# Performance work log

Measured on AMD Instinct MI355X. Metric: run time of the kernel, lower is better.

Reference implementation:

```python
"""Hybrid streaming-encoder block (one trunk layer).

Hymba-style meta tokens are prepended, then each layer applies a pre-RMSNorm
parallel token-mixing sub-layer with two branches computed from one combined input
projection:
  A) differential attention (Diff-Transformer) with ALiBi and the block-causal chunk mask,
  B) forgetting attention (FoX) with per-head data-dependent forget gates and a per-frame causal mask.
Each branch is projected to D_MODEL, and the two are merged by per-channel sigmoid gates
computed from the normalised input (Griffin-style). One output projection and a residual add
follow. Next comes a pre-RMSNorm SwiGLU FFN with a residual add, then a final RMSNorm.
Meta tokens are dropped at the end.

Input  x: (BATCH, SEQ, D_MODEL) float32
Output  : (BATCH, SEQ, D_MODEL)
"""
import math
import jax, jax.numpy as jnp
from jax import lax
import numpy as np

D_MODEL = 2048
BATCH = 4
SEQ = 8192
DEPTH = 1

CHUNK = 64
N_META = 16
Q_BLOCK = 128
N_DIFF_HEADS = 4
DIFF_HEAD_DIM = 128
DIFF_WIDTH = N_DIFF_HEADS * 2 * DIFF_HEAD_DIM
N_FOX_HEADS = 8
FOX_HEAD_DIM = 128
FOX_WIDTH = N_FOX_HEADS * FOX_HEAD_DIM
D_FF = -(-8 * D_MODEL // (3 * 256)) * 256
RMS_EPS = 1e-6
SUBLN_EPS = 1e-5
SPLIT_SIZES = [DIFF_WIDTH, DIFF_WIDTH, DIFF_WIDTH, FOX_WIDTH, FOX_WIDTH, FOX_WIDTH,
               N_FOX_HEADS, D_MODEL, D_MODEL]
SPLIT_OFFSETS = np.cumsum(SPLIT_SIZES)[:-1].tolist()
N_IN_COLS = int(sum(SPLIT_SIZES))


def _rms_norm(x, g, eps):
    xf = x.astype(jnp.float32)
    y = xf * lax.rsqrt(jnp.mean(xf * xf, axis=-1, keepdims=True) + eps)
    return (y * g.astype(jnp.float32)).astype(x.dtype)


def _chunk_id(pos):
    return jnp.where(pos < N_META, 0, 1 + (pos - N_META) // CHUNK)


def _alibi_slopes(n):
    return jnp.asarray([2.0 ** (-8.0 * (i + 1) / n) for i in range(n)], dtype=jnp.float32)


def _diff_attention(q, k, v, lam, slopes, pos):
    b, l = q.shape[0], q.shape[1]
    n_blk = l // Q_BLOCK
    key_chunk = _chunk_id(pos)
    q_blk = jnp.moveaxis(q.reshape(b, n_blk, Q_BLOCK, N_DIFF_HEADS, 2, DIFF_HEAD_DIM), 1, 0)
    pos_blk = pos.reshape(n_blk, Q_BLOCK)
    scale = DIFF_HEAD_DIM ** -0.5

    def one_block(args):
        qi, pi = args
        s = jnp.einsum("bqhcd,bkhcd->bhcqk", qi, k).astype(jnp.float32) * scale
        dist = jnp.abs(pi[:, None] - pos[None, :]).astype(jnp.float32)
        s = s - slopes[:, None, None, None] * dist
        visible = key_chunk[None, :] <= _chunk_id(pi)[:, None]
        p = jax.nn.softmax(jnp.where(visible, s, -jnp.inf), axis=-1)
        w = p[:, :, 0] - lam * p[:, :, 1]
        return jnp.einsum("bhqk,bkhe->bqhe", w.astype(v.dtype), v)

    o = lax.map(one_block, (q_blk, pos_blk))
    return jnp.moveaxis(o, 0, 1).reshape(b, l, N_DIFF_HEADS, 2 * DIFF_HEAD_DIM)


def _forgetting_attention(q, k, v, log_f, pos):
    b, l = q.shape[0], q.shape[1]
    n_blk = l // Q_BLOCK
    cum = jnp.moveaxis(jnp.cumsum(log_f, axis=1), 2, 1)
    q_blk = jnp.moveaxis(q.reshape(b, n_blk, Q_BLOCK, N_FOX_HEADS, FOX_HEAD_DIM), 1, 0)
    c_blk = jnp.moveaxis(cum.reshape(b, N_FOX_HEADS, n_blk, Q_BLOCK), 2, 0)
    pos_blk = pos.reshape(n_blk, Q_BLOCK)
    scale = FOX_HEAD_DIM ** -0.5

    def one_block(args):
        qi, ci, pi = args
        s = (jnp.einsum("bqhd,bkhd->bhqk", qi, k).astype(jnp.float32) * scale
             + (ci[:, :, :, None] - cum[:, :, None, :]))
        visible = pos[None, :] <= pi[:, None]
        p = jax.nn.softmax(jnp.where(visible, s, -jnp.inf), axis=-1)
        return jnp.einsum("bhqk,bkhd->bqhd", p.astype(v.dtype), v)

    o = lax.map(one_block, (q_blk, c_blk, pos_blk))
    return jnp.moveaxis(o, 0, 1).reshape(b, l, N_FOX_HEADS * FOX_HEAD_DIM)


def _hybrid_layer(h, pos, slopes, lambda_init, g_mix, w_in, lambda_q1, lambda_k1, lambda_q2,
                  lambda_k2, g_subln, b_f, w_branch_a, w_branch_f, w_out, g_ffn, w_gate,
                  w_up, w_down):
    b, l, _ = h.shape
    u = _rms_norm(h, g_mix, RMS_EPS)
    z = u @ w_in
    qa, ka, va, qf, kf, vf, zf, za_gate, zf_gate = jnp.split(z, SPLIT_OFFSETS, axis=-1)

    lam = (jnp.exp(jnp.sum(lambda_q1.astype(jnp.float32) * lambda_k1.astype(jnp.float32)))
           - jnp.exp(jnp.sum(lambda_q2.astype(jnp.float32) * lambda_k2.astype(jnp.float32)))
           + lambda_init)
    oa = _diff_attention(qa.reshape(b, l, N_DIFF_HEADS, 2, DIFF_HEAD_DIM),
                         ka.reshape(b, l, N_DIFF_HEADS, 2, DIFF_HEAD_DIM),
                         va.reshape(b, l, N_DIFF_HEADS, 2 * DIFF_HEAD_DIM),
                         lam, slopes, pos)
    oa = (_rms_norm(oa, g_subln, SUBLN_EPS) * (1.0 - lambda_init)).reshape(b, l, DIFF_WIDTH)

    log_f = jax.nn.log_sigmoid(zf.astype(jnp.float32) + b_f.astype(jnp.float32))
    of = _forgetting_attention(qf.reshape(b, l, N_FOX_HEADS, FOX_HEAD_DIM),
                               kf.reshape(b, l, N_FOX_HEADS, FOX_HEAD_DIM),
                               vf.reshape(b, l, N_FOX_HEADS, FOX_HEAD_DIM),
                               log_f, pos)

    merged = jax.nn.sigmoid(za_gate) * (oa @ w_branch_a) + jax.nn.sigmoid(zf_gate) * (of @ w_branch_f)
    h = h + merged @ w_out

    v2 = _rms_norm(h, g_ffn, RMS_EPS)
    h = h + (jax.nn.silu(v2 @ w_gate) * (v2 @ w_up)) @ w_down
    return h


def setup_inputs(seed: int = 0) -> dict:
    key = jax.random.key(seed)
    ks = jax.random.split(key, 20)
    f32 = jnp.float32

    def nrm(k, shape, scale):
        return jax.random.normal(k, shape, f32) * scale

    return {
        "x": nrm(ks[0], (BATCH, SEQ, D_MODEL), 1.0),
        "meta": nrm(ks[1], (N_META, D_MODEL), 1.0),
        "g_mix": 1.0 + nrm(ks[2], (DEPTH, D_MODEL), 0.02),
        "w_in": nrm(ks[3], (DEPTH, D_MODEL, N_IN_COLS), D_MODEL ** -0.5),
        "lambda_q1": nrm(ks[4], (DEPTH, DIFF_HEAD_DIM), 0.1),
        "lambda_k1": nrm(ks[5], (DEPTH, DIFF_HEAD_DIM), 0.1),
        "lambda_q2": nrm(ks[6], (DEPTH, DIFF_HEAD_DIM), 0.1),
        "lambda_k2": nrm(ks[7], (DEPTH, DIFF_HEAD_DIM), 0.1),
        "g_subln": 1.0 + nrm(ks[8], (DEPTH, 2 * DIFF_HEAD_DIM), 0.02),
        "b_f": jax.random.uniform(ks[9], (DEPTH, N_FOX_HEADS), f32, 1.0, 4.0),
        "w_branch_a": nrm(ks[10], (DEPTH, DIFF_WIDTH, D_MODEL), DIFF_WIDTH ** -0.5),
        "w_branch_f": nrm(ks[11], (DEPTH, FOX_WIDTH, D_MODEL), FOX_WIDTH ** -0.5),
        "w_out": nrm(ks[12], (DEPTH, D_MODEL, D_MODEL), D_MODEL ** -0.5),
        "g_ffn": 1.0 + nrm(ks[13], (DEPTH, D_MODEL), 0.02),
        "w_gate": nrm(ks[14], (DEPTH, D_MODEL, D_FF), D_MODEL ** -0.5),
        "w_up": nrm(ks[15], (DEPTH, D_MODEL, D_FF), D_MODEL ** -0.5),
        "w_down": nrm(ks[16], (DEPTH, D_FF, D_MODEL), D_FF ** -0.5),
        "g_final": 1.0 + nrm(ks[17], (D_MODEL,), 0.02),
    }


def reference(x, meta, g_mix, w_in, lambda_q1, lambda_k1, lambda_q2, lambda_k2, g_subln, b_f,
              w_branch_a, w_branch_f, w_out, g_ffn, w_gate, w_up, w_down, g_final):
    b, s, _ = x.shape
    l_real = s + N_META
    l_pad = -(-l_real // Q_BLOCK) * Q_BLOCK
    h = jnp.concatenate([jnp.broadcast_to(meta[None].astype(x.dtype), (b, N_META, D_MODEL)), x], axis=1)
    h = jnp.pad(h, ((0, 0), (0, l_pad - l_real), (0, 0)))
    pos = jnp.arange(l_pad, dtype=jnp.int32)
    slopes = _alibi_slopes(N_DIFF_HEADS)
    for i in range(DEPTH):
        lambda_init = 0.8 - 0.6 * math.exp(-0.3 * i)
        h = _hybrid_layer(h, pos, slopes, lambda_init, g_mix[i], w_in[i], lambda_q1[i],
                          lambda_k1[i], lambda_q2[i], lambda_k2[i], g_subln[i], b_f[i],
                          w_branch_a[i], w_branch_f[i], w_out[i], g_ffn[i], w_gate[i],
                          w_up[i], w_down[i])
    h = _rms_norm(h, g_final, RMS_EPS)
    return h[:, N_META:N_META + s]
```

## Files before the change

kernel.hip:

```cpp
#include <hip/hip_runtime.h>
#include <hip/hip_cooperative_groups.h>
#include <cstdio>
#include <cstdint>
namespace cg = cooperative_groups;

#ifndef ONE_LAUNCH
#define ONE_LAUNCH 1
#endif

typedef unsigned short bf16_t;
typedef short bf16x8 __attribute__((ext_vector_type(8)));
typedef short s16x4 __attribute__((ext_vector_type(4)));
typedef float f32x4 __attribute__((ext_vector_type(4)));
typedef float f32x16 __attribute__((ext_vector_type(16)));
typedef unsigned u32x4 __attribute__((ext_vector_type(4)));
typedef unsigned u32x2 __attribute__((ext_vector_type(2)));

constexpr int DM = 2048, NBATCH = 4, SEQ = 8192, NMETA = 16;
constexpr int VPAD = 48;
constexpr int LB = 8256;
constexpr int M = NBATCH * LB;
constexpr int NINC = 10248;
constexpr int N1 = 10240;
constexpr int DFF = 5632, N5 = 2 * DFF;
constexpr int NHD = 48;

constexpr size_t SZ_W1T = (size_t)N1 * DM * 2, SZ_WAT = (size_t)DM * 1024 * 2, SZ_WOT = (size_t)DM * DM * 2, SZ_W5T = (size_t)N5 * DM * 2, SZ_WDT = (size_t)DM * DFF * 2;
constexpr size_t WS_W1T = 0, WS_WAT = WS_W1T + SZ_W1T, WS_WFT = WS_WAT + SZ_WAT, WS_WOT = WS_WFT + SZ_WAT, WS_W5T = WS_WOT + SZ_WOT, WS_WDT = WS_W5T + SZ_W5T;
constexpr size_t WS_RA = WS_WDT + SZ_WDT;
constexpr size_t SZ_RA = (size_t)M * DM * 2;
constexpr size_t WS_RB = WS_RA + SZ_RA;
constexpr size_t SZ_RB = (size_t)NHD * M * 128 * 2;
constexpr size_t WS_RG = WS_RB + SZ_RB;
constexpr size_t SZ_RG = (size_t)M * 4096 * 2;
constexpr size_t WS_RSTD1 = WS_RG + SZ_RG, WS_SSQ2 = WS_RSTD1 + (size_t)M * 4, WS_SSQ3 = WS_SSQ2 + (size_t)M * 4;
constexpr size_t WS_LOGF = WS_SSQ3 + (size_t)M * 4, WS_CUM = WS_LOGF + (size_t)32 * LB * 4;
constexpr size_t WS_SCR = WS_CUM + (size_t)32 * LB * 4;
constexpr size_t WS_END = WS_SCR + (size_t)256 * 262144;
constexpr int LDS_BYTES = 131072;

namespace pg8 {
#define PG8_LAS __attribute__((address_space(3)))
constexpr int BM = 256, BK = 64, HALF = 128, HTB = HALF * BK * 2, STAGE_BYTES = 8 * HTB, NXCD = 8, WGM = 8;
__host__ __device__ __forceinline__ int lds_byte(int r, int c) { const int st = (r >> 4) * 2 + (c >> 5), rr = r & 15, cc = c & 31, ob = rr * 64 + cc * 2; return st * 1024 + (ob ^ (((ob >> 9) & 1) << 5)); }
__host__ __device__ __forceinline__ void stage_rc(int b, int& R, int& C) { const int st = b / 1024, sb = b % 1024, swz = sb ^ (((sb >> 9) & 1) << 5); R = (st >> 1) * 16 + swz / 64; C = (st & 1) * 32 + (swz % 64) / 2; }
__host__ __device__ __forceinline__ int perm32(int rho) { const int n = rho >> 4, i = rho & 15; return 8 * (i >> 2) + 4 * n + (i & 3); }
struct Unit { int pm, pn; };
struct Gemm { const bf16_t* A; const bf16_t* Bt; int M, N, K; };
struct StaticOrder {
    int nM, nN, nwg, G, c;
// ... 120 lines not shown
    for (int o = 32; o >= 1; o >>= 1) v += __shfl_xor(v, o);
    return v;
}

typedef f32x4 Acc[2][2][4][2];
struct Epi1 { static constexpr bool PERM = true;
    bf16_t* QKV; bf16_t* GATES; const float* rstd;
    __device__ __forceinline__ void operator()(const Acc& acc, const pg8::Unit& u, int wr, int wc, int fr, int fq) const {
        const int row0 = u.pm * 256 + wr * 64 + fr;
        if (u.pn < 24) {
#pragma unroll
            for (int ai = 0; ai < 2; ++ai)
#pragma unroll
                for (int m = 0; m < 4; ++m) { const int row = row0 + ai * 128 + m * 16; const float rs = rstd[row];
#pragma unroll
                    for (int bj = 0; bj < 2; ++bj) { bf16_t* dst = QKV + ((size_t)(2 * u.pn + bj) * M + row) * 128 + wc * 32 + 8 * fq;
                        *(u32x4*)dst = pack8u(acc[ai][bj][m][0] * rs, acc[ai][bj][m][1] * rs); } }
        } else {
            const int colb = (u.pn - 24) * 256 + wc * 32 + 8 * fq;
#pragma unroll
            for (int ai = 0; ai < 2; ++ai)
#pragma unroll
                for (int m = 0; m < 4; ++m) { const int row = row0 + ai * 128 + m * 16; const float rs = rstd[row];
#pragma unroll
                    for (int bj = 0; bj < 2; ++bj) { f32x4 v0 = acc[ai][bj][m][0] * rs, v1 = acc[ai][bj][m][1] * rs;
#pragma unroll
                        for (int j = 0; j < 4; ++j) { v0[j] = sigmoidf_(v0[j]); v1[j] = sigmoidf_(v1[j]); }
                        *(u32x4*)(GATES + (size_t)row * 4096 + colb + bj * 128) = pack8u(v0, v1); } }
        }
    }
};
// ... 19 lines not shown
#pragma unroll
            for (int m = 0; m < 4; ++m) { const int row = row0 + ai * 128 + m * 16;
#pragma unroll
                for (int bj = 0; bj < 2; ++bj) { const int col = col0 + bj * 128; f32x4 g0, g1; unpack8(*(const u32x4*)(GATES + (size_t)row * 4096 + 2048 + col), g0, g1);
                    const float* s = TMP + (size_t)row * DM + col; const f32x4 t0 = *(const f32x4*)s, t1 = *(const f32x4*)(s + 4);
                    *(u32x4*)(MERGED + (size_t)row * DM + col) = pack8u(t0 + acc[ai][bj][m][0] * g0, t1 + acc[ai][bj][m][1] * g1); } }
    }
};
struct Epi4 { static constexpr bool PERM = true;
    const float* x; float* out; bf16_t* H1B; float* ssq;
    __device__ __forceinline__ void operator()(const Acc& acc, const pg8::Unit& u, int wr, int wc, int fr, int fq) const {
        const int row0 = u.pm * 256 + wr * 64 + fr, col0 = u.pn * 256 + wc * 32 + 8 * fq;
#pragma unroll
        for (int ai = 0; ai < 2; ++ai)
#pragma unroll
            for (int m = 0; m < 4; ++m) { const int row = row0 + ai * 128 + m * 16; const int b = row / LB, vp = row - b * LB;
                if (vp >= 64) { const size_t orow = (size_t)b * SEQ + (vp - 64); float ss = 0.f;
#pragma unroll
                    for (int bj = 0; bj < 2; ++bj) { const int col = col0 + bj * 128; const float* xs = x + orow * DM + col;
                        const f32x4 h0 = *(const f32x4*)xs + acc[ai][bj][m][0], h1 = *(const f32x4*)(xs + 4) + acc[ai][bj][m][1];
                        float* d = out + orow * DM + col; *(f32x4*)d = h0; *(f32x4*)(d + 4) = h1;
                        *(u32x4*)(H1B + (size_t)row * DM + col) = pack8u(h0, h1);
                        ss += (h0[0] * h0[0] + h0[1] * h0[1]) + (h0[2] * h0[2] + h0[3] * h0[3]) + (h1[0] * h1[0] + h1[1] * h1[1]) + (h1[2] * h1[2] + h1[3] * h1[3]); }
                    ss += __shfl_xor(ss, 16); ss += __shfl_xor(ss, 32);
                    if (fq == 0) unsafeAtomicAdd(ssq + row, ss);
                } else { float ss = 0.f; ss += __shfl_xor(ss, 16); ss += __shfl_xor(ss, 32); (void)ss; } }
    }
};
struct Epi5 { static constexpr bool PERM = true;
    const float* ssq; bf16_t* ACT;
    __device__ __forceinline__ void operator()(const Acc& acc, const pg8::Unit& u, int wr, int wc, int fr, int fq) const {
        const int row0 = u.pm * 256 + wr * 64 + fr, col0 = u.pn * 128 + wc * 32 + 8 * fq;
#pragma unroll
        for (int ai = 0; ai < 2; ++ai)
#pragma unroll
            for (int m = 0; m < 4; ++m) { const int row = row0 + ai * 128 + m * 16; const float rs = __builtin_amdgcn_rsqf(ssq[row] * (1.0f / 2048.0f) + 1e-6f);
                f32x4 o[2];
#pragma unroll
                for (int n = 0; n < 2; ++n) { const f32x4 g = acc[ai][0][m][n] * rs, up = acc[ai][1][m][n] * rs;
#pragma unroll
                    for (int j = 0; j < 4; ++j) o[n][j] = g[j] * sigmoidf_(g[j]) * up[j]; }
                *(u32x4*)(ACT + (size_t)row * DFF + col0) = pack8u(o[0], o[1]); }
    }
};
struct Epi6 { static constexpr bool PERM = true;
    float* out; float* ssq;
    __device__ __forceinline__ void operator()(const Acc& acc, const pg8::Unit& u, int wr, int wc, int fr, int fq) const {
        const int row0 = u.pm * 256 + wr * 64 + fr, col0 = u.pn * 256 + wc * 32 + 8 * fq;
#pragma unroll
        for (int ai = 0; ai < 2; ++ai)
#pragma unroll
            for (int m = 0; m < 4; ++m) { const int row = row0 + ai * 128 + m * 16; const int b = row / LB, vp = row - b * LB;
                if (vp >= 64) { const size_t orow = (size_t)b * SEQ + (vp - 64); float ss = 0.f;
#pragma unroll
                    for (int bj = 0; bj < 2; ++bj) { const int col = col0 + bj * 128; float* d = out + orow * DM + col;
                        const f32x4 h0 = *(const f32x4*)d + acc[ai][bj][m][0], h1 = *(const f32x4*)(d + 4) + acc[ai][bj][m][1];
                        *(f32x4*)d = h0; *(f32x4*)(d + 4) = h1;
                        ss += (h0[0] * h0[0] + h0[1] * h0[1]) + (h0[2] * h0[2] + h0[3] * h0[3]) + (h1[0] * h1[0] + h1[1] * h1[1]) + (h1[2] * h1[2] + h1[3] * h1[3]); }
                    ss += __shfl_xor(ss, 16); ss += __shfl_xor(ss, 32);
                    if (fq == 0) unsafeAtomicAdd(ssq + row, ss);
                } else { float ss = 0.f; ss += __shfl_xor(ss, 16); ss += __shfl_xor(ss, 32); (void)ss; } }
    }
};

namespace att {
constexpr int D = 128, NW = 8, QBLK = 32, KVBLK = 64, QB = 256;
constexpr int SHM_V = KVBLK * D * 2, SHM_K = KVBLK * D * 2;
constexpr int LDS_WS = 2 * SHM_V + 2 * SHM_K;
constexpr int LDS_TAB = LDS_WS + NW * 64 * 4;
constexpr float SCALE = 0.08838834764831845f;
constexpr float THR = 8.f;
#define KSWZ(row, colB) ((row) * 256 + ((colB) ^ (((row) & 7) << 4)))
#define SBAR() __builtin_amdgcn_sched_barrier(0)
__device__ __forceinline__ int v_st(int k, int c) { const int kk = (k & ~0xC) | ((k & 4) << 1) | ((k & 8) >> 1); return ((kk >> 3) * 4 + (c >> 5)) * 512 + ((kk & 7) * 32 + (c & 31)) * 2; }
__device__ __forceinline__ int v_rd_base(int lane) { return ((lane & 3) << 3) | (((lane >> 2) & 3) << 6) | (((lane >> 4) & 1) << 5) | (((lane >> 5) & 1) << 8); }
constexpr int v_rd_off(int d0, int ks, int half) { return d0 * 512 + ks * 4096 + half * 2048; }
// ... 51 lines not shown
}
template <int VB>
__device__ __forceinline__ void pv_tile(f32x16* o, int vb0, bf16x8 pa0, bf16x8 pa1, bf16x8 pa2, bf16x8 pa3) {
#define TRRD(dst, off) asm volatile("ds_read_b64_tr_b16 %0, %1 offset:%2" : "=&v"(dst) : "v"(vb0), "i"(off) : "memory")
#define PV_D0(d0) do { s16x4 l0, l1, l2, l3, h0, h1, h2, h3; constexpr int b_ = VB * SHM_V + v_rd_off(d0, 0, 0); \
        TRRD(l0, b_); TRRD(h0, b_ + 2048); TRRD(l1, b_ + 4096); TRRD(h1, b_ + 6144); TRRD(l2, b_ + 8192); TRRD(h2, b_ + 10240); TRRD(l3, b_ + 12288); TRRD(h3, b_ + 14336); \
        asm volatile("s_waitcnt lgkmcnt(0)" ::: "memory"); SBAR();   \
        o[d0] = __builtin_amdgcn_mfma_f32_32x32x16_bf16(pa0, (bf16x8){l0[0], l0[1], l0[2], l0[3], h0[0], h0[1], h0[2], h0[3]}, o[d0], 0, 0, 0);   \
        o[d0] = __builtin_amdgcn_mfma_f32_32x32x16_bf16(pa1, (bf16x8){l1[0], l1[1], l1[2], l1[3], h1[0], h1[1], h1[2], h1[3]}, o[d0], 0, 0, 0);   \
        o[d0] = __builtin_amdgcn_mfma_f32_32x32x16_bf16(pa2, (bf16x8){l2[0], l2[1], l2[2], l2[3], h2[0], h2[1], h2[2], h2[3]}, o[d0], 0, 0, 0);   \
        o[d0] = __builtin_amdgcn_mfma_f32_32x32x16_bf16(pa3, (bf16x8){l3[0], l3[1], l3[2], l3[3], h3[0], h3[1], h3[2], h3[3]}, o[d0], 0, 0, 0); } while (0)
    PV_D0(0); PV_D0(1); PV_D0(2); PV_D0(3);
#undef PV_D0
#undef TRRD
}
struct Blk { const bf16_t* Q; const bf16_t* K; const bf16_t* V; bf16_t* O; int P0; int mode; float s2; };
struct Seam { bf16x8 qr[8]; bf16x8 st_v0, st_v1, st_k0, st_k1; };
#define ROW(p, k0, rr) ((p) + (size_t)((k0) + (rr)) * D + sc)
#define VMW() asm volatile("s_waitcnt vmcnt(0)" ::: "memory")
#define VMWN(n) asm volatile("s_waitcnt vmcnt(%0)" :: "i"(n) : "memory")
#define SLOAD_H(Kp, Vp, k0) do { S.st_v0 = load8(ROW(Vp, k0, sr)); S.st_v1 = load8(ROW(Vp, k0, 32 + sr));              \
                         S.st_k0 = load8(ROW(Kp, k0, sr)); S.st_k1 = load8(ROW(Kp, k0, 32 + sr)); } while (0)
#define SWRITE_HK(bf) do { *(bf16x8*)(K_lds + (bf) * SHM_K + kws) = S.st_k0; *(bf16x8*)(K_lds + (bf) * SHM_K + kws + 32 * 256) = S.st_k1; } while (0)
#define SWRITE_HV(bf) do { *(bf16x8*)(V_lds + (bf) * SHM_V + vst0) = S.st_v0; *(bf16x8*)(V_lds + (bf) * SHM_V + vst1) = S.st_v1; } while (0)
#define SWRITE_H(bf) do { SWRITE_HV(bf); SWRITE_HK(bf); } while (0)
__device__ __forceinline__ void attn_prime(const Blk& cur, char* lds, Seam& S, const int tid) {
    const int wid = __builtin_amdgcn_readfirstlane(tid >> 6), lane = tid & 63, r32 = lane & 31, hi = lane >> 5;
    const int sr = tid >> 4, sc = (tid & 15) * 8, kws = KSWZ(sr, sc * 2); char* K_lds = lds + 2 * SHM_V;
    for (int d0 = 0; d0 < 8; ++d0) S.qr[d0] = load8(cur.Q + (size_t)(wid * QBLK + r32) * D + d0 * 16 + hi * 8);
    SLOAD_H(cur.K, cur.V, 0); VMW(); SWRITE_HK(0);
    __syncthreads();
}
__device__ __forceinline__ void attn_block(const Blk& cur, const Blk& nxt, char* lds, Seam& S, float lam, float* scrT, float* scrD, const float* g_subln, const int tid) {
    const int wid = __builtin_amdgcn_readfirstlane(tid >> 6), lane = tid & 63, r32 = lane & 31, hi = lane >> 5;
    const int NT = (cur.P0 + QB - 1) / KVBLK + 1;
    const int qlo = cur.P0 + wid * QBLK;
    const int qt4 = qlo + r32 - 4 * hi;
    const bool isdiff = cur.mode != 0;
    char* V_lds = lds; char* K_lds = lds + 2 * SHM_V;
    float* ws = (float*)(lds + LDS_WS) + wid * 64; float* li_l = ws, * al_l = ws + 32;
    float m_reg = -1e30f, l_reg = 0; f32x16 o[4] = {};
    const int sr = tid >> 4, sc = (tid & 15) * 8, vst0 = v_st(sr, sc), vst1 = v_st(32 + sr, sc), kws = KSWZ(sr, sc * 2);
    const int vb0 = (int)(uintptr_t)V_lds + v_rd_base(lane);
    const bf16_t* Kh = cur.K; const bf16_t* Vh = cur.V;
#define RESC(a) do { if (__any((a) < 1.f)) { if (hi == 0) al_l[r32] = (a); asm volatile("s_waitcnt lgkmcnt(0)" ::: "memory");              \
// ... 17 lines not shown
        finishSM(PY0, PY1, alY, l_reg, pa0, pa1, pa2, pa3); SBAR();                                                           \
        if ((t) + 1 < NT) { SLOAD_H(Kh, Vh, KBASE((t) + 1)); SBAR(); }                                               \
        pv_tile<VB>(o, vb0, pa0, pa1, pa2, pa3); MASKT(PX0, PX1, (t)); partialSM(PX0, PX1, m_reg, mnX, alX);                                        \
        __syncthreads();                                                                                                      \
        if ((t) + 1 < NT) { VMW(); SWRITE_H(SB_); }                                                                          \
        RESC(alX); __syncthreads(); } while (0)
    for (int t = 1; t + 1 < NT; t += 2) {
        HALF_STEP(pB0, pB1, mnB, alB, pA0, pA1, alA, t, 1, 0, 0);
        HALF_STEP(pA0, pA1, mnA, alA, pB0, pB1, alB, t + 1, 0, 1, 1);
    }
    const bool even = (NT & 1) == 0;
    if (even) { SBAR(); qkt<1>(pB0, pB1, K_lds, r32, hi, S.qr); SBAR(); }
    { int t2 = tid; asm volatile("" : "+v"(t2));
      const int sr2 = t2 >> 4, sc2 = (t2 & 15) * 8, l2 = t2 & 63;
      const unsigned off = (unsigned)(sr2 * D + sc2);
      S.st_v0 = load8(nxt.V + off); S.st_v1 = load8(nxt.V + off + 32 * D); S.st_k0 = load8(nxt.K + off); S.st_k1 = load8(nxt.K + off + 32 * D); SBAR();
      const unsigned qoff = (unsigned)((wid * QBLK + (l2 & 31)) * D + (l2 >> 5) * 8);
#pragma unroll
      for (int d0 = 0; d0 < 8; ++d0) S.qr[d0] = load8(nxt.Q + qoff + d0 * 16); }
    SBAR();
    finishSM(pA0, pA1, alA, l_reg, pa0, pa1, pa2, pa3); SBAR();
    pv_tile<0>(o, vb0, pa0, pa1, pa2, pa3);
    if (even) { MASKT(pB0, pB1, NT - 1); partialSM(pB0, pB1, m_reg, mnB, alB); __syncthreads(); RESC(alB);
        finishSM(pB0, pB1, alB, l_reg, pa0, pa1, pa2, pa3); SBAR(); pv_tile<1>(o, vb0, pa0, pa1, pa2, pa3); }
    SBAR(); SEAM_K0();
    int ln = lane; asm volatile("" : "+v"(ln));
    const int r32e = ln & 31;
    if (hi == 0) li_l[r32] = l_reg; asm volatile("s_waitcnt lgkmcnt(0)" ::: "memory");
    float rli[16];
#pragma unroll
    for (int r = 0; r < 16; ++r) rli[r] = __builtin_amdgcn_rcpf(li_l[crow(r, hi)]);
// ... 90 lines not shown
    extern __shared__ __attribute__((aligned(16))) unsigned char lds[];
    cg::grid_group grid = cg::this_grid();
    const int wid = __builtin_amdgcn_readfirstlane(threadIdx.x >> 6), G = gridDim.x, bx = blockIdx.x;
    unsigned char* ws = p.ws;
    bf16_t* W1T = (bf16_t*)(ws + WS_W1T); bf16_t* WAT = (bf16_t*)(ws + WS_WAT); bf16_t* WFT = (bf16_t*)(ws + WS_WFT); bf16_t* WOT = (bf16_t*)(ws + WS_WOT);
    bf16_t* W5T = (bf16_t*)(ws + WS_W5T); bf16_t* WDT = (bf16_t*)(ws + WS_WDT);
    bf16_t* XB = (bf16_t*)(ws + WS_RA); bf16_t* OA = (bf16_t*)(ws + WS_RA); bf16_t* OF = (bf16_t*)(ws + WS_RA + (size_t)M * 1024 * 2); bf16_t* H1B = (bf16_t*)(ws + WS_RA);
    bf16_t* QKV = (bf16_t*)(ws + WS_RB); float* TMP = (float*)(ws + WS_RB); bf16_t* MERGED = (bf16_t*)(ws + WS_RB + (size_t)M * DM * 4); bf16_t* ACT = (bf16_t*)(ws + WS_RB);
    bf16_t* GATES = (bf16_t*)(ws + WS_RG);
    float* RSTD1 = (float*)(ws + WS_RSTD1); float* SSQ2 = (float*)(ws + WS_SSQ2); float* SSQ3 = (float*)(ws + WS_SSQ3);
    float* LOGF = (float*)(ws + WS_LOGF); float* CUM = (float*)(ws + WS_CUM);
    const int lo = p.ph_lo, hi_ = p.ph_hi;
#define IN(k) (lo <= (k) && (k) < hi_)
#define SEAM(k) do { if (IN(k) && IN((k) + 1)) grid.sync(); } while (0)

    if (IN(0)) {
        const int lane = fresh_lane(), tid = wid * 64 + lane;
        float* tile = (float*)lds;
        const float* w_in = p.in[3];
        transpose_job(w_in, NINC, 0, 96, DM, W1T, -1, p.in[2], tile, tid);
        transpose_job(w_in, NINC, 6152, 64, DM, W1T + (size_t)6144 * DM, -1, p.in[2], tile, tid);
        transpose_job(p.in[10], DM, 0, 32, 1024, WAT, -1, nullptr, tile, tid);
        transpose_job(p.in[11], DM, 0, 32, 1024, WFT, -1, nullptr, tile, tid);
        transpose_job(p.in[12], DM, 0, 32, DM, WOT, -1, nullptr, tile, tid);
        transpose_job(p.in[14], DFF, 0, 88, DM, W5T, 0, p.in[13], tile, tid);
        transpose_job(p.in[15], DFF, 0, 88, DM, W5T, 1, p.in[13], tile, tid);
        transpose_job(p.in[16], DM, 0, 32, DFF, WDT, -1, nullptr, tile, tid);
        float* WF = (float*)lds;
        for (int k = tid; k < DM; k += 512) { const float g = p.in[2][k]; const f32x4 a = *(const f32x4*)(w_in + (size_t)k * NINC + 6144), b = *(const f32x4*)(w_in + (size_t)k * NINC + 6148);
#pragma unroll
            for (int j = 0; j < 4; ++j) { WF[j * DM + k] = a[j] * g; WF[(4 + j) * DM + k] = b[j] * g; } }
        __syncthreads();
        const float* x = p.in[0]; const float* meta = p.in[1]; const float* b_f = p.in[9];
        for (int row = bx * 8 + wid; row < M; row += G * 8) {
            const int b = row / LB, vp = row - b * LB;
            const float* src = vp >= 64 ? x + ((size_t)b * SEQ + (vp - 64)) * DM : meta + (size_t)(vp >= VPAD ? vp - VPAD : 0) * DM;
            f32x4 v[8]; float ss = 0.f; float zf[8];
#pragma unroll
            for (int j = 0; j < 8; ++j) zf[j] = 0.f;
#pragma unroll
            for (int i = 0; i < 8; ++i) { v[i] = *(const f32x4*)(src + i * 256 + lane * 4); if (vp < VPAD) v[i] = (f32x4){0.f, 0.f, 0.f, 0.f};
                ss += (v[i][0] * v[i][0] + v[i][1] * v[i][1]) + (v[i][2] * v[i][2] + v[i][3] * v[i][3]); }
#pragma unroll
            for (int i = 0; i < 8; ++i) {
                u32x2 w; w.x = pg8::cvt_pk_bf16(v[i][0], v[i][1]); w.y = pg8::cvt_pk_bf16(v[i][2], v[i][3]);
                *(u32x2*)(XB + (size_t)row * DM + i * 256 + lane * 4) = w;
#pragma unroll
                for (int j = 0; j < 8; ++j) { const f32x4 wv = *(const f32x4*)(WF + j * DM + i * 256 + lane * 4); zf[j] += (v[i][0] * wv[0] + v[i][1] * wv[1]) + (v[i][2] * wv[2] + v[i][3] * wv[3]); } }
            ss = wave_sum(ss);
#pragma unroll
            for (int j = 0; j < 8; ++j) zf[j] = wave_sum(zf[j]);
            const float rs = __builtin_amdgcn_rsqf(ss * (1.0f / 2048.0f) + 1e-6f);
            if (lane == 0) { RSTD1[row] = rs; SSQ2[row] = 0.f; SSQ3[row] = 0.f; }
            if (lane < 8) { float zz = zf[0];
#pragma unroll
                for (int j = 1; j < 8; ++j) zz = (lane == j) ? zf[j] : zz;
                const float y = zz * rs + b_f[lane];
                const float lf = fminf(y, 0.f) - log1pf(__expf(-fabsf(y)));
                LOGF[(size_t)(b * 8 + lane) * LB + vp] = vp >= VPAD ? lf : 0.f; }
        }
        __syncthreads();
    }
    SEAM(0);

    if (IN(1)) {
        const int lane = fresh_lane(), tid = wid * 64 + lane;
        if (bx < 32) {
            const float* srcp = LOGF + (size_t)bx * LB; float* dstp = CUM + (size_t)bx * LB; float* red = (float*)lds;
            const int i0 = tid * 17; float vals[17]; float s = 0.f;
#pragma unroll
            for (int i = 0; i < 17; ++i) { const int k = i0 + i; vals[i] = k < LB ? srcp[k] : 0.f; s += vals[i]; vals[i] = s; }
            float incl = s;
#pragma unroll
            for (int o = 1; o < 64; o <<= 1) { const float t = __shfl_up(incl, o); if (lane >= o) incl += t; }
            if (lane == 63) red[wid] = incl;
            __syncthreads();
            float base = incl - s;
            for (int w = 0; w < wid; ++w) base += red[w];
#pragma unroll
            for (int i = 0; i < 17; ++i) { const int k = i0 + i; if (k < LB) dstp[k] = (base + vals[i]) * 11.313708498984761f; }
            __syncthreads();
        }
        pg8::Gemm g{XB, W1T, M, N1, DM}; pg8::StaticOrder S; S.init(M, N1, G, bx);
        Epi1 E{QKV, GATES, RSTD1};
        pg8::gemm_phase<Epi1, pg8::StaticOrder>((PG8_LAS unsigned char*)lds, g, S, E, wid * 64 + fresh_lane());
    }
    SEAM(1);

    if (IN(2)) {
        const int lane = fresh_lane(), tid = wid * 64 + lane;
        float lam;
        { const float* q1 = p.in[4]; const float* k1 = p.in[5]; const float* q2 = p.in[6]; const float* k2 = p.in[7];
          float s1 = q1[lane] * k1[lane] + q1[lane + 64] * k1[lane + 64], s2 = q2[lane] * k2[lane] + q2[lane + 64] * k2[lane + 64];
          s1 = wave_sum(s1); s2 = wave_sum(s2); lam = __expf(s1) - __expf(s2) + 0.2f; lam = __uint_as_float(__builtin_amdgcn_readfirstlane(__float_as_uint(lam))); }
        const float* g_subln = p.in[8];
        float* scrT = (float*)(ws + WS_SCR + (size_t)bx * 262144); float* scrD = scrT + 32768;
        float* tabw = (float*)(lds + att::LDS_TAB);
        const int vcu = (G % 8 == 0) ? (bx % 8) * (G / 8) + bx / 8 : bx;
        const int nsi = (256 - vcu + G - 1) / G;
        const int nbp = nsi * 12;
        auto desc = [&](int bp) -> att::Blk {
            const int s = vcu + (bp / 12) * G, idx = bp % 12; att::Blk r;
            if (idx < 4) { const int pr = 2 * s + (idx >> 1), bh = pr >> 4, y = pr & 15, qb = (idx & 1) ? 31 - y : y, b = bh >> 3, h = bh & 7;
                const size_t rb = (size_t)b * LB; r.P0 = 64 + 256 * qb; r.mode = 0; r.s2 = 0.f;
                r.Q = QKV + ((size_t)(24 + h) * M + rb + r.P0) * 128; r.K = QKV + ((size_t)(32 + h) * M + rb) * 128; r.V = QKV + ((size_t)(40 + h) * M + rb) * 128;
                r.O = OF + (rb + r.P0) * 1024 + h * 128; }
            else { const int j = idx - 4, sel = j >> 2, pass = j & 3, e = pass >> 1, c = pass & 1, bh = s >> 4, y = s & 15, qb = sel ? 31 - y : y, b = bh >> 2, h = bh & 3;
                const size_t rb = (size_t)b * LB; r.P0 = 64 + 256 * qb; r.mode = (c == 0) ? 1 : (e == 0 ? 2 : 3);
                r.s2 = 2.0f * 11.313708498984761f * (h == 0 ? 0.25f : h == 1 ? 0.0625f : h == 2 ? 0.015625f : 0.00390625f);
                r.Q = QKV + ((size_t)(2 * h + c) * M + rb + r.P0) * 128; r.K = QKV + ((size_t)(8 + 2 * h + c) * M + rb) * 128; r.V = QKV + ((size_t)(16 + 2 * h + e) * M + rb) * 128;
                r.O = OA + (rb + r.P0) * 1024 + h * 256; }
            return r; };
        if (nbp > 0) {
            att::Seam S;
            att::Blk cur = desc(0);
            att::attn_prime(cur, (char*)lds, S, wid * 64 + fresh_lane());
            for (int bp = 0; bp < nbp; ++bp) {
                const att::Blk nxt = desc(bp + 1 < nbp ? bp + 1 : bp);
                { const int s = vcu + (bp / 12) * G, idx = bp % 12; const int nk = cur.P0 + 256; const int tt = wid * 64 + fresh_lane();
                  if (idx < 4) { const int pr = 2 * s + (idx >> 1), bh = pr >> 4; const float* cm = CUM + (size_t)bh * LB; const float cref = cm[cur.P0];
                      for (int k = tt; k < nk; k += 512) tabw[k] = cref - cm[k]; }
                  else { const float sl = 0.5f * cur.s2; for (int k = tt; k < nk; k += 512) tabw[k] = sl * (float)(k - cur.P0); } }
                __syncthreads();
                att::attn_block(cur, nxt, (char*)lds, S, lam, scrT, scrD, g_subln, wid * 64 + fresh_lane());
                cur = nxt;
            }
        }
        asm volatile("s_waitcnt vmcnt(0)" ::: "memory");
        __syncthreads();
    }
    SEAM(2);

    if (IN(3)) {
        { pg8::Gemm g{OA, WAT, M, DM, 1024}; pg8::StaticOrder S; S.init(M, DM, G, bx); Epi3a E{TMP, GATES};
          pg8::gemm_phase<Epi3a, pg8::StaticOrder>((PG8_LAS unsigned char*)lds, g, S, E, wid * 64 + fresh_lane()); }
        { pg8::Gemm g{OF, WFT, M, DM, 1024}; pg8::StaticOrder S; S.init(M, DM, G, bx); Epi3b E{TMP, GATES, MERGED};
          pg8::gemm_phase<Epi3b, pg8::StaticOrder>((PG8_LAS unsigned char*)lds, g, S, E, wid * 64 + fresh_lane()); }
    }
    SEAM(3);

    if (IN(4)) {
        pg8::Gemm g{MERGED, WOT, M, DM, DM}; pg8::StaticOrder S; S.init(M, DM, G, bx); Epi4 E{p.in[0], p.out, H1B, SSQ2};
        pg8::gemm_phase<Epi4, pg8::StaticOrder>((PG8_LAS unsigned char*)lds, g, S, E, wid * 64 + fresh_lane());
    }
    SEAM(4);

    if (IN(5)) {
        pg8::Gemm g{H1B, W5T, M, N5, DM}; pg8::StaticOrder S; S.init(M, N5, G, bx); Epi5 E{SSQ2, ACT};
        pg8::gemm_phase<Epi5, pg8::StaticOrder>((PG8_LAS unsigned char*)lds, g, S, E, wid * 64 + fresh_lane());
    }
    SEAM(5);

    if (IN(6)) {
        pg8::Gemm g{ACT, WDT, M, DM, DFF}; pg8::StaticOrder S; S.init(M, DM, G, bx); Epi6 E{p.out, SSQ3};
        pg8::gemm_phase<Epi6, pg8::StaticOrder>((PG8_LAS unsigned char*)lds, g, S, E, wid * 64 + fresh_lane());
    }
    SEAM(6);

    if (IN(7)) {
        const int lane = fresh_lane();
        const float* gfin = p.in[17];
        f32x4 gv[8];
#pragma unroll
        for (int i = 0; i < 8; ++i) gv[i] = *(const f32x4*)(gfin + i * 256 + lane * 4);
        for (int orow = bx * 8 + wid; orow < NBATCH * SEQ; orow += G * 8) {
            const int b = orow / SEQ, t = orow - b * SEQ; const int row = b * LB + 64 + t;
            const float rs = __builtin_amdgcn_rsqf(SSQ3[row] * (1.0f / 2048.0f) + 1e-6f);
            float* d = p.out + (size_t)orow * DM + lane * 4;
#pragma unroll
            for (int i = 0; i < 8; ++i) { const f32x4 v = *(const f32x4*)(d + i * 256); *(f32x4*)(d + i * 256) = v * rs * gv[i]; }
        }
    }
#undef IN
#undef SEAM
}

extern "C" void kernel_launch(void* const* d_in, const int* in_sizes, int n_in, void* d_out, int out_size, void* d_ws, size_t ws_size, hipStream_t stream) {
    static int grid = 0;
    if (grid == 0) {
        if (n_in != 18 || ws_size < WS_END) { fprintf(stderr, "kernel_launch: need 18 inputs and >= %zu bytes of workspace (got %d, %zu)\n", (size_t)WS_END, n_in, ws_size); grid = -1; return; }
        int dev = 0, cus = 0, per_cu = 0;
// ... 22 lines not shown
```

Measured before the change: 7.329 ms.

## Compute shared meta-token rows once instead of per batch in padded layout

```diff
diff --git a/kernel.hip b/kernel.hip
--- a/kernel.hip
+++ b/kernel.hip
@@ -4,6 +4,9 @@
 #include <cstdint>
 namespace cg = cooperative_groups;
 
+#ifndef REP_PHASE
+#define REP_PHASE -1
+#endif
 #ifndef ONE_LAUNCH
 #define ONE_LAUNCH 1
 #endif
@@ -19,7 +22,8 @@
 constexpr int DM = 2048, NBATCH = 4, SEQ = 8192, NMETA = 16;
 constexpr int VPAD = 48;
 constexpr int LB = 8256;
-constexpr int M = NBATCH * LB;
+constexpr int M = NBATCH * SEQ;
+constexpr int MQ = M + 64;
 constexpr int NINC = 10248;
 constexpr int N1 = 10240;
 constexpr int DFF = 5632, N5 = 2 * DFF;
@@ -28,12 +32,12 @@
 constexpr size_t SZ_W1T = (size_t)N1 * DM * 2, SZ_WAT = (size_t)DM * 1024 * 2, SZ_WOT = (size_t)DM * DM * 2, SZ_W5T = (size_t)N5 * DM * 2, SZ_WDT = (size_t)DM * DFF * 2;
 constexpr size_t WS_W1T = 0, WS_WAT = WS_W1T + SZ_W1T, WS_WFT = WS_WAT + SZ_WAT, WS_WOT = WS_WFT + SZ_WAT, WS_W5T = WS_WOT + SZ_WOT, WS_WDT = WS_W5T + SZ_W5T;
 constexpr size_t WS_RA = WS_WDT + SZ_WDT;
-constexpr size_t SZ_RA = (size_t)M * DM * 2;
+constexpr size_t SZ_RA = (size_t)MQ * DM * 2;
 constexpr size_t WS_RB = WS_RA + SZ_RA;
-constexpr size_t SZ_RB = (size_t)NHD * M * 128 * 2;
+constexpr size_t SZ_RB = (size_t)NHD * MQ * 128 * 2;
 constexpr size_t WS_RG = WS_RB + SZ_RB;
 constexpr size_t SZ_RG = (size_t)M * 4096 * 2;
-constexpr size_t WS_RSTD1 = WS_RG + SZ_RG, WS_SSQ2 = WS_RSTD1 + (size_t)M * 4, WS_SSQ3 = WS_SSQ2 + (size_t)M * 4;
+constexpr size_t WS_RSTD1 = WS_RG + SZ_RG, WS_SSQ2 = WS_RSTD1 + (size_t)MQ * 4, WS_SSQ3 = WS_SSQ2 + (size_t)M * 4;
 constexpr size_t WS_LOGF = WS_SSQ3 + (size_t)M * 4, WS_CUM = WS_LOGF + (size_t)32 * LB * 4;
 constexpr size_t WS_SCR = WS_CUM + (size_t)32 * LB * 4;
 constexpr size_t WS_END = WS_SCR + (size_t)256 * 262144;
@@ -184,7 +188,7 @@
 #pragma unroll
                 for (int m = 0; m < 4; ++m) { const int row = row0 + ai * 128 + m * 16; const float rs = rstd[row];
 #pragma unroll
-                    for (int bj = 0; bj < 2; ++bj) { bf16_t* dst = QKV + ((size_t)(2 * u.pn + bj) * M + row) * 128 + wc * 32 + 8 * fq;
+                    for (int bj = 0; bj < 2; ++bj) { bf16_t* dst = QKV + ((size_t)(2 * u.pn + bj) * MQ + row) * 128 + wc * 32 + 8 * fq;
                         *(u32x4*)dst = pack8u(acc[ai][bj][m][0] * rs, acc[ai][bj][m][1] * rs); } }
         } else {
             const int colb = (u.pn - 24) * 256 + wc * 32 + 8 * fq;
@@ -234,8 +238,7 @@
 #pragma unroll
         for (int ai = 0; ai < 2; ++ai)
 #pragma unroll
-            for (int m = 0; m < 4; ++m) { const int row = row0 + ai * 128 + m * 16; const int b = row / LB, vp = row - b * LB;
-                if (vp >= 64) { const size_t orow = (size_t)b * SEQ + (vp - 64); float ss = 0.f;
+            for (int m = 0; m < 4; ++m) { const int row = row0 + ai * 128 + m * 16; const size_t orow = (size_t)row; float ss = 0.f;
 #pragma unroll
                     for (int bj = 0; bj < 2; ++bj) { const int col = col0 + bj * 128; const float* xs = x + orow * DM + col;
                         const f32x4 h0 = *(const f32x4*)xs + acc[ai][bj][m][0], h1 = *(const f32x4*)(xs + 4) + acc[ai][bj][m][1];
@@ -243,8 +246,7 @@
                         *(u32x4*)(H1B + (size_t)row * DM + col) = pack8u(h0, h1);
                         ss += (h0[0] * h0[0] + h0[1] * h0[1]) + (h0[2] * h0[2] + h0[3] * h0[3]) + (h1[0] * h1[0] + h1[1] * h1[1]) + (h1[2] * h1[2] + h1[3] * h1[3]); }
                     ss += __shfl_xor(ss, 16); ss += __shfl_xor(ss, 32);
-                    if (fq == 0) unsafeAtomicAdd(ssq + row, ss);
-                } else { float ss = 0.f; ss += __shfl_xor(ss, 16); ss += __shfl_xor(ss, 32); (void)ss; } }
+                    if (fq == 0) unsafeAtomicAdd(ssq + row, ss); }
     }
 };
 struct Epi5 { static constexpr bool PERM = true;
@@ -270,16 +272,14 @@
 #pragma unroll
         for (int ai = 0; ai < 2; ++ai)
 #pragma unroll
-            for (int m = 0; m < 4; ++m) { const int row = row0 + ai * 128 + m * 16; const int b = row / LB, vp = row - b * LB;
-                if (vp >= 64) { const size_t orow = (size_t)b * SEQ + (vp - 64); float ss = 0.f;
+            for (int m = 0; m < 4; ++m) { const int row = row0 + ai * 128 + m * 16; const size_t orow = (size_t)row; float ss = 0.f;
 #pragma unroll
                     for (int bj = 0; bj < 2; ++bj) { const int col = col0 + bj * 128; float* d = out + orow * DM + col;
                         const f32x4 h0 = *(const f32x4*)d + acc[ai][bj][m][0], h1 = *(const f32x4*)(d + 4) + acc[ai][bj][m][1];
                         *(f32x4*)d = h0; *(f32x4*)(d + 4) = h1;
                         ss += (h0[0] * h0[0] + h0[1] * h0[1]) + (h0[2] * h0[2] + h0[3] * h0[3]) + (h1[0] * h1[0] + h1[1] * h1[1]) + (h1[2] * h1[2] + h1[3] * h1[3]); }
                     ss += __shfl_xor(ss, 16); ss += __shfl_xor(ss, 32);
-                    if (fq == 0) unsafeAtomicAdd(ssq + row, ss);
-                } else { float ss = 0.f; ss += __shfl_xor(ss, 16); ss += __shfl_xor(ss, 32); (void)ss; } }
+                    if (fq == 0) unsafeAtomicAdd(ssq + row, ss); }
     }
 };
 
@@ -361,7 +361,7 @@
 #undef PV_D0
 #undef TRRD
 }
-struct Blk { const bf16_t* Q; const bf16_t* K; const bf16_t* V; bf16_t* O; int P0; int mode; float s2; };
+struct Blk { const bf16_t* Q; const bf16_t* K; const bf16_t* V; const bf16_t* K0; const bf16_t* V0; bf16_t* O; int P0; int mode; float s2; };
 struct Seam { bf16x8 qr[8]; bf16x8 st_v0, st_v1, st_k0, st_k1; };
 #define ROW(p, k0, rr) ((p) + (size_t)((k0) + (rr)) * D + sc)
 #define VMW() asm volatile("s_waitcnt vmcnt(0)" ::: "memory")
@@ -375,7 +375,7 @@
     const int wid = __builtin_amdgcn_readfirstlane(tid >> 6), lane = tid & 63, r32 = lane & 31, hi = lane >> 5;
     const int sr = tid >> 4, sc = (tid & 15) * 8, kws = KSWZ(sr, sc * 2); char* K_lds = lds + 2 * SHM_V;
     for (int d0 = 0; d0 < 8; ++d0) S.qr[d0] = load8(cur.Q + (size_t)(wid * QBLK + r32) * D + d0 * 16 + hi * 8);
-    SLOAD_H(cur.K, cur.V, 0); VMW(); SWRITE_HK(0);
+    SLOAD_H(cur.K0, cur.V0, 0); VMW(); SWRITE_HK(0);
     __syncthreads();
 }
 __device__ __forceinline__ void attn_block(const Blk& cur, const Blk& nxt, char* lds, Seam& S, float lam, float* scrT, float* scrD, const float* g_subln, const int tid) {
@@ -423,7 +423,7 @@
     { int t2 = tid; asm volatile("" : "+v"(t2));
       const int sr2 = t2 >> 4, sc2 = (t2 & 15) * 8, l2 = t2 & 63;
       const unsigned off = (unsigned)(sr2 * D + sc2);
-      S.st_v0 = load8(nxt.V + off); S.st_v1 = load8(nxt.V + off + 32 * D); S.st_k0 = load8(nxt.K + off); S.st_k1 = load8(nxt.K + off + 32 * D); SBAR();
+      S.st_v0 = load8(nxt.V0 + off); S.st_v1 = load8(nxt.V0 + off + 32 * D); S.st_k0 = load8(nxt.K0 + off); S.st_k1 = load8(nxt.K0 + off + 32 * D); SBAR();
       const unsigned qoff = (unsigned)((wid * QBLK + (l2 & 31)) * D + (l2 >> 5) * 8);
 #pragma unroll
       for (int d0 = 0; d0 < 8; ++d0) S.qr[d0] = load8(nxt.Q + qoff + d0 * 16); }
@@ -544,7 +544,8 @@
 #define IN(k) (lo <= (k) && (k) < hi_)
 #define SEAM(k) do { if (IN(k) && IN((k) + 1)) grid.sync(); } while (0)
 
-    if (IN(0)) {
+    for (int rep_ = 0; rep_ < (REP_PHASE == 0 ? 2 : 1); ++rep_) if (IN(0)) {
+        if (rep_) grid.sync();
         const int lane = fresh_lane(), tid = wid * 64 + lane;
         float* tile = (float*)lds;
         const float* w_in = p.in[3];
@@ -562,14 +563,14 @@
             for (int j = 0; j < 4; ++j) { WF[j * DM + k] = a[j] * g; WF[(4 + j) * DM + k] = b[j] * g; } }
         __syncthreads();
         const float* x = p.in[0]; const float* meta = p.in[1]; const float* b_f = p.in[9];
-        for (int row = bx * 8 + wid; row < M; row += G * 8) {
-            const int b = row / LB, vp = row - b * LB;
-            const float* src = vp >= 64 ? x + ((size_t)b * SEQ + (vp - 64)) * DM : meta + (size_t)(vp >= VPAD ? vp - VPAD : 0) * DM;
+        for (int job = bx * 8 + wid; job < M + NMETA; job += G * 8) {
+            const bool ismeta = job >= M; const int row = ismeta ? job + VPAD : job;
+            const float* src = ismeta ? meta + (size_t)(job - M) * DM : x + (size_t)job * DM;
             f32x4 v[8]; float ss = 0.f; float zf[8];
 #pragma unroll
             for (int j = 0; j < 8; ++j) zf[j] = 0.f;
 #pragma unroll
-            for (int i = 0; i < 8; ++i) { v[i] = *(const f32x4*)(src + i * 256 + lane * 4); if (vp < VPAD) v[i] = (f32x4){0.f, 0.f, 0.f, 0.f};
+            for (int i = 0; i < 8; ++i) { v[i] = *(const f32x4*)(src + i * 256 + lane * 4);
                 ss += (v[i][0] * v[i][0] + v[i][1] * v[i][1]) + (v[i][2] * v[i][2] + v[i][3] * v[i][3]); }
 #pragma unroll
             for (int i = 0; i < 8; ++i) {
@@ -581,19 +582,24 @@
 #pragma unroll
             for (int j = 0; j < 8; ++j) zf[j] = wave_sum(zf[j]);
             const float rs = __builtin_amdgcn_rsqf(ss * (1.0f / 2048.0f) + 1e-6f);
-            if (lane == 0) { RSTD1[row] = rs; SSQ2[row] = 0.f; SSQ3[row] = 0.f; }
+            if (lane == 0) { RSTD1[row] = rs; if (!ismeta) { SSQ2[row] = 0.f; SSQ3[row] = 0.f; } }
             if (lane < 8) { float zz = zf[0];
 #pragma unroll
                 for (int j = 1; j < 8; ++j) zz = (lane == j) ? zf[j] : zz;
                 const float y = zz * rs + b_f[lane];
                 const float lf = fminf(y, 0.f) - log1pf(__expf(-fabsf(y)));
-                LOGF[(size_t)(b * 8 + lane) * LB + vp] = vp >= VPAD ? lf : 0.f; }
+                if (!ismeta) { const int b = job >> 13, t = job & (SEQ - 1); LOGF[(size_t)(b * 8 + lane) * LB + 64 + t] = lf; }
+                else { const int vp = VPAD + (job - M);
+#pragma unroll
+                    for (int b = 0; b < NBATCH; ++b) LOGF[(size_t)(b * 8 + lane) * LB + vp] = lf; } }
         }
+        if (bx == 0) for (int i = tid; i < 32 * VPAD; i += 512) LOGF[(size_t)(i / VPAD) * LB + (i % VPAD)] = 0.f;
         __syncthreads();
     }
     SEAM(0);
 
-    if (IN(1)) {
+    for (int rep_ = 0; rep_ < (REP_PHASE == 1 ? 2 : 1); ++rep_) if (IN(1)) {
+        if (rep_) grid.sync();
         const int lane = fresh_lane(), tid = wid * 64 + lane;
         if (bx < 32) {
             const float* srcp = LOGF + (size_t)bx * LB; float* dstp = CUM + (size_t)bx * LB; float* red = (float*)lds;
@@ -611,13 +617,37 @@
             for (int i = 0; i < 17; ++i) { const int k = i0 + i; if (k < LB) dstp[k] = (base + vals[i]) * 11.313708498984761f; }
             __syncthreads();
         }
+        {
+            bf16_t* xm = (bf16_t*)lds;
+            for (int i = tid; i < 16 * 256; i += 512) *(u32x4*)(xm + (size_t)i * 8) = *(const u32x4*)(XB + (size_t)(M + VPAD) * DM + (size_t)i * 8);
+            { const int i = bx * 512 + tid; if (i < 32 * VPAD * 16) { const int sl = i / (VPAD * 16), r = (i / 16) % VPAD, ch = i % 16; const int hd = sl < 16 ? 8 + sl : 16 + sl;
+                *(u32x4*)(QKV + ((size_t)hd * MQ + M + r) * 128 + ch * 8) = (u32x4){0u, 0u, 0u, 0u}; } }
+            __syncthreads();
+            for (int c0 = bx * 16; c0 < 4096; c0 += G * 16) {
+#pragma unroll 1
+                for (int cc = 0; cc < 2; ++cc) { const int c = c0 + wid * 2 + cc, sl = c >> 7, hd = sl < 16 ? 8 + sl : 16 + sl, n = hd * 128 + (c & 127);
+                    f32x4 wa[8];
+#pragma unroll
+                    for (int q = 0; q < 4; ++q) unpack8(*(const u32x4*)(W1T + (size_t)n * DM + lane * 32 + q * 8), wa[2 * q], wa[2 * q + 1]);
+                    float mine = 0.f;
+#pragma unroll 1
+                    for (int j = 0; j < 16; ++j) { float a = 0.f;
+#pragma unroll
+                        for (int q = 0; q < 4; ++q) { f32x4 x0, x1; unpack8(*(const u32x4*)(xm + (size_t)j * DM + lane * 32 + q * 8), x0, x1);
+                            a += (x0[0] * wa[2 * q][0] + x0[1] * wa[2 * q][1]) + (x0[2] * wa[2 * q][2] + x0[3] * wa[2 * q][3]) + (x1[0] * wa[2 * q + 1][0] + x1[1] * wa[2 * q + 1][1]) + (x1[2] * wa[2 * q + 1][2] + x1[3] * wa[2 * q + 1][3]); }
+                        a = wave_sum(a); mine = (lane == j) ? a : mine; }
+                    if (lane < 16) { const float v = mine * RSTD1[M + VPAD + lane]; QKV[((size_t)hd * MQ + M + VPAD + lane) * 128 + (c & 127)] = (bf16_t)(pg8::cvt_pk_bf16(v, v) & 0xffffu); } }
+            }
+            __syncthreads();
+        }
         pg8::Gemm g{XB, W1T, M, N1, DM}; pg8::StaticOrder S; S.init(M, N1, G, bx);
         Epi1 E{QKV, GATES, RSTD1};
         pg8::gemm_phase<Epi1, pg8::StaticOrder>((PG8_LAS unsigned char*)lds, g, S, E, wid * 64 + fresh_lane());
     }
     SEAM(1);
 
-    if (IN(2)) {
+    for (int rep_ = 0; rep_ < (REP_PHASE == 2 ? 2 : 1); ++rep_) if (IN(2)) {
+        if (rep_) grid.sync();
         const int lane = fresh_lane(), tid = wid * 64 + lane;
         float lam;
         { const float* q1 = p.in[4]; const float* k1 = p.in[5]; const float* q2 = p.in[6]; const float* k2 = p.in[7];
@@ -632,14 +662,16 @@
         auto desc = [&](int bp) -> att::Blk {
             const int s = vcu + (bp / 12) * G, idx = bp % 12; att::Blk r;
             if (idx < 4) { const int pr = 2 * s + (idx >> 1), bh = pr >> 4, y = pr & 15, qb = (idx & 1) ? 31 - y : y, b = bh >> 3, h = bh & 7;
-                const size_t rb = (size_t)b * LB; r.P0 = 64 + 256 * qb; r.mode = 0; r.s2 = 0.f;
-                r.Q = QKV + ((size_t)(24 + h) * M + rb + r.P0) * 128; r.K = QKV + ((size_t)(32 + h) * M + rb) * 128; r.V = QKV + ((size_t)(40 + h) * M + rb) * 128;
-                r.O = OF + (rb + r.P0) * 1024 + h * 128; }
+                const size_t rb = (size_t)b * SEQ + 256 * qb; r.P0 = 64 + 256 * qb; r.mode = 0; r.s2 = 0.f;
+                r.Q = QKV + ((size_t)(24 + h) * MQ + rb) * 128; r.K = QKV + ((size_t)(32 + h) * MQ + (size_t)b * SEQ) * 128 - 64 * 128; r.V = QKV + ((size_t)(40 + h) * MQ + (size_t)b * SEQ) * 128 - 64 * 128;
+                r.K0 = QKV + ((size_t)(32 + h) * MQ + M) * 128; r.V0 = QKV + ((size_t)(40 + h) * MQ + M) * 128;
+                r.O = OF + rb * 1024 + h * 128; }
             else { const int j = idx - 4, sel = j >> 2, pass = j & 3, e = pass >> 1, c = pass & 1, bh = s >> 4, y = s & 15, qb = sel ? 31 - y : y, b = bh >> 2, h = bh & 3;
-                const size_t rb = (size_t)b * LB; r.P0 = 64 + 256 * qb; r.mode = (c == 0) ? 1 : (e == 0 ? 2 : 3);
+                const size_t rb = (size_t)b * SEQ + 256 * qb; r.P0 = 64 + 256 * qb; r.mode = (c == 0) ? 1 : (e == 0 ? 2 : 3);
                 r.s2 = 2.0f * 11.313708498984761f * (h == 0 ? 0.25f : h == 1 ? 0.0625f : h == 2 ? 0.015625f : 0.00390625f);
-                r.Q = QKV + ((size_t)(2 * h + c) * M + rb + r.P0) * 128; r.K = QKV + ((size_t)(8 + 2 * h + c) * M + rb) * 128; r.V = QKV + ((size_t)(16 + 2 * h + e) * M + rb) * 128;
-                r.O = OA + (rb + r.P0) * 1024 + h * 256; }
+                r.Q = QKV + ((size_t)(2 * h + c) * MQ + rb) * 128; r.K = QKV + ((size_t)(8 + 2 * h + c) * MQ + (size_t)b * SEQ) * 128 - 64 * 128; r.V = QKV + ((size_t)(16 + 2 * h + e) * MQ + (size_t)b * SEQ) * 128 - 64 * 128;
+                r.K0 = QKV + ((size_t)(8 + 2 * h + c) * MQ + M) * 128; r.V0 = QKV + ((size_t)(16 + 2 * h + e) * MQ + M) * 128;
+                r.O = OA + rb * 1024 + h * 256; }
             return r; };
         if (nbp > 0) {
             att::Seam S;
@@ -661,7 +693,8 @@
     }
     SEAM(2);
 
-    if (IN(3)) {
+    for (int rep_ = 0; rep_ < (REP_PHASE == 3 ? 2 : 1); ++rep_) if (IN(3)) {
+        if (rep_) grid.sync();
         { pg8::Gemm g{OA, WAT, M, DM, 1024}; pg8::StaticOrder S; S.init(M, DM, G, bx); Epi3a E{TMP, GATES};
           pg8::gemm_phase<Epi3a, pg8::StaticOrder>((PG8_LAS unsigned char*)lds, g, S, E, wid * 64 + fresh_lane()); }
         { pg8::Gemm g{OF, WFT, M, DM, 1024}; pg8::StaticOrder S; S.init(M, DM, G, bx); Epi3b E{TMP, GATES, MERGED};
@@ -675,7 +708,8 @@
     }
     SEAM(4);
 
-    if (IN(5)) {
+    for (int rep_ = 0; rep_ < (REP_PHASE == 5 ? 2 : 1); ++rep_) if (IN(5)) {
+        if (rep_) grid.sync();
         pg8::Gemm g{H1B, W5T, M, N5, DM}; pg8::StaticOrder S; S.init(M, N5, G, bx); Epi5 E{SSQ2, ACT};
         pg8::gemm_phase<Epi5, pg8::StaticOrder>((PG8_LAS unsigned char*)lds, g, S, E, wid * 64 + fresh_lane());
     }
@@ -694,7 +728,7 @@
 #pragma unroll
         for (int i = 0; i < 8; ++i) gv[i] = *(const f32x4*)(gfin + i * 256 + lane * 4);
         for (int orow = bx * 8 + wid; orow < NBATCH * SEQ; orow += G * 8) {
-            const int b = orow / SEQ, t = orow - b * SEQ; const int row = b * LB + 64 + t;
+            const int row = orow;
             const float rs = __builtin_amdgcn_rsqf(SSQ3[row] * (1.0f / 2048.0f) + 1e-6f);
             float* d = p.out + (size_t)orow * DM + lane * 4;
 #pragma unroll
```

New measurement: 7.024 ms. 1.04x faster.
